# Optimization experiments

Measured on AMD Instinct MI355X. Metric: run time of the kernel, lower is better.

The kernel has to match this reference:

```python
"""Hybrid bidirectional encoder layer (parallel gated GLA + differential-attention branches).

Inputs : x_prompt (BATCH, SEQ, D_MODEL), x_sample (DEC_BATCH, DEC_SEQ, D_MODEL),
         c_prompt (BATCH, D_MODEL), c_sample (DEC_BATCH, D_MODEL), shared weights.
Outputs: (y_prompt (BATCH, SEQ, D_MODEL), y_sample (DEC_BATCH, DEC_SEQ, D_MODEL)).

Per layer: adaLN-modulated RMSNorm -> one combined input projection whose columns
feed (A) bidirectional chunked gated linear attention (GLA) with low-rank
forget gates and (B) bidirectional differential softmax attention with rotary
positions; each branch output is multiplied by its SiLU gate path, projected to
D_MODEL, merged by per-channel sigmoid gates, passed through one output
projection, scaled by the adaLN gate and added to the residual. A final RMSNorm
follows the trunk.
"""
import math
import jax, jax.numpy as jnp
from jax import lax
import numpy as np

D_MODEL = 1024
BATCH = 1
SEQ = 16384
DEPTH = 1
DEC_BATCH = 8
DEC_SEQ = 4096

GLA_HEADS = 4
GLA_DK = D_MODEL // 2
GLA_DV = D_MODEL
GLA_HK = GLA_DK // GLA_HEADS
GLA_HV = GLA_DV // GLA_HEADS
GLA_RANK = 16
GLA_LOGIT_NORM = 16.0
GLA_CHUNK = 64
DIFF_HEAD_DIM = 64
DIFF_HEADS = D_MODEL // (2 * DIFF_HEAD_DIM)
DIFF_QK = DIFF_HEADS * 2 * DIFF_HEAD_DIM
DIFF_DV = DIFF_HEADS * 2 * DIFF_HEAD_DIM
ROPE_THETA = 10000.0
Q_BLOCK = 128
EPS = 1e-6

SPLIT_SIZES = (GLA_DK, GLA_DK, GLA_DV, GLA_DV, 2 * GLA_RANK,
               DIFF_QK, DIFF_QK, DIFF_DV, DIFF_DV, D_MODEL, D_MODEL)
IN_COLS = sum(SPLIT_SIZES)


def rms_norm(x, gain):
    xf = x.astype(jnp.float32)
    y = xf * lax.rsqrt(jnp.mean(xf * xf, axis=-1, keepdims=True) + EPS)
    return y.astype(x.dtype) * gain


def rope(x):
    L, d = x.shape[1], x.shape[-1]
    half = d // 2
    inv = 1.0 / (ROPE_THETA ** (jnp.arange(half, dtype=jnp.float32) / half))
    ang = jnp.arange(L, dtype=jnp.float32)[:, None] * inv[None, :]
    cos = jnp.cos(ang)[None, :, None, None, :]
    sin = jnp.sin(ang)[None, :, None, None, :]
    xf = x.astype(jnp.float32)
    x1, x2 = xf[..., :half], xf[..., half:]
    out = jnp.concatenate([x1 * cos - x2 * sin, x1 * sin + x2 * cos], axis=-1)
    return out.astype(x.dtype)


def gla_chunk_step(state, inp):
    q, k, v, g = inp
    C = q.shape[-2]
    b = jnp.cumsum(g, axis=-2)
    o_inter = jnp.einsum('zbhcd,zbhde->zbhce', q * jnp.exp(b), state)
    causal = jnp.tril(jnp.ones((C, C), dtype=bool))
    rel = b[..., :, None, :] - b[..., None, :, :]
    decay = jnp.exp(jnp.where(causal[:, :, None], rel, -jnp.inf))
    scores = jnp.einsum('zbhid,zbhjd,zbhijd->zbhij', q, k, decay)
    o = o_inter + jnp.einsum('zbhij,zbhje->zbhie', scores, v)
    b_last = b[..., -1:, :]
    state = (jnp.exp(b_last[..., 0, :])[..., None] * state
             + jnp.einsum('zbhcd,zbhce->zbhde', k * jnp.exp(b_last - b), v))
    return state, o


def bidirectional_gla(q, k, v, g_fwd, g_bwd):
    B, L, H, dk = q.shape
    dv = v.shape[-1]
    n = L // GLA_CHUNK
    flip = lambda t: jnp.flip(t, axis=1)

    def to_chunks(fwd, bwd):
        t = jnp.stack([fwd, bwd], axis=0).astype(jnp.float32)
        t = t.reshape(2, B, n, GLA_CHUNK, H, t.shape[-1])
        return t.transpose(2, 0, 1, 4, 3, 5)

    xs = (to_chunks(q, flip(q)), to_chunks(k, flip(k)),
          to_chunks(v, flip(v)), to_chunks(g_fwd, flip(g_bwd)))
    state0 = jnp.zeros((2, B, H, dk, dv), jnp.float32)
    _, o = lax.scan(gla_chunk_step, state0, xs)
    o = o.transpose(1, 2, 0, 4, 3, 5).reshape(2, B, L, H, dv)
    return (o[0] + flip(o[1])).astype(v.dtype)


def diff_attention(q, k, v, lam):
    B, L, H, _, d = q.shape
    nb = L // Q_BLOCK
    scale = d ** -0.5
    qb = q.reshape(B, nb, Q_BLOCK, H, 2, d).transpose(1, 0, 2, 3, 4, 5)

    def block(qblk):
        s = jnp.einsum('bqhzd,bkhzd->bhzqk', qblk, k,
                       preferred_element_type=jnp.float32) * scale
        p = jax.nn.softmax(s, axis=-1)
        p = p[:, :, 0] - lam * p[:, :, 1]
        return jnp.einsum('bhqk,bkhe->bqhe', p.astype(v.dtype), v)

    o = lax.map(block, qb)
    return o.transpose(1, 0, 2, 3, 4).reshape(B, L, H, 2 * d)


def encoder_layer(x, c, lam_init, w_ada, b_ada, norm_gain, w_in, w_alpha, b_alpha,
                  gla_norm_gain, lambda_q, lambda_k, diff_norm_gain,
                  w_bo_gla, w_bo_diff, w_out):
    B, L, _ = x.shape
    mod = jax.nn.silu(c) @ w_ada + b_ada
    shift, scale, gate = jnp.split(mod, 3, axis=-1)
    h = rms_norm(x, norm_gain) * (1.0 + scale[:, None, :]) + shift[:, None, :]

    proj = h @ w_in
    points = np.cumsum(SPLIT_SIZES)[:-1].tolist()
    (a_q, a_k, a_v, a_z, a_low, d_q, d_k, d_v, d_z, m_gla, m_diff) = jnp.split(proj, points, axis=-1)

    q = (a_q * (GLA_HK ** -0.5)).reshape(B, L, GLA_HEADS, GLA_HK)
    k = a_k.reshape(B, L, GLA_HEADS, GLA_HK)
    v = a_v.reshape(B, L, GLA_HEADS, GLA_HV)
    low = a_low.reshape(B, L, 2, GLA_RANK)
    logits = jnp.einsum('blzr,zrk->blzk', low, w_alpha) + b_alpha
    log_alpha = jax.nn.log_sigmoid(logits.astype(jnp.float32)) / GLA_LOGIT_NORM
    g_fwd = log_alpha[:, :, 0].reshape(B, L, GLA_HEADS, GLA_HK)
    g_bwd = log_alpha[:, :, 1].reshape(B, L, GLA_HEADS, GLA_HK)
    o_gla = bidirectional_gla(q, k, v, g_fwd, g_bwd)
    o_gla = rms_norm(o_gla, gla_norm_gain).reshape(B, L, GLA_DV) * jax.nn.silu(a_z)
    y_gla = o_gla @ w_bo_gla

    lq = lambda_q.astype(jnp.float32)
    lk = lambda_k.astype(jnp.float32)
    lam = jnp.exp(jnp.sum(lq[0] * lk[0])) - jnp.exp(jnp.sum(lq[1] * lk[1])) + lam_init
    dq = rope(d_q.reshape(B, L, DIFF_HEADS, 2, DIFF_HEAD_DIM))
    dk = rope(d_k.reshape(B, L, DIFF_HEADS, 2, DIFF_HEAD_DIM))
    dv = d_v.reshape(B, L, DIFF_HEADS, 2 * DIFF_HEAD_DIM)
    o_diff = diff_attention(dq, dk, dv, lam)
    o_diff = rms_norm(o_diff, diff_norm_gain) * (1.0 - lam_init)
    o_diff = o_diff.reshape(B, L, DIFF_DV) * jax.nn.silu(d_z)
    y_diff = o_diff @ w_bo_diff

    merged = jax.nn.sigmoid(m_gla) * y_gla + jax.nn.sigmoid(m_diff) * y_diff
    return x + gate[:, None, :] * (merged @ w_out)


def setup_inputs(seed: int = 0) -> dict:
    key = jax.random.key(seed)
    ks = jax.random.split(key, 20)
    f32 = jnp.float32
    nrm = lambda k, shape, s: jax.random.normal(k, shape, f32) * s
    return {
        "x_prompt": nrm(ks[0], (BATCH, SEQ, D_MODEL), 1.0),
        "x_sample": nrm(ks[1], (DEC_BATCH, DEC_SEQ, D_MODEL), 1.0),
        "c_prompt": nrm(ks[2], (BATCH, D_MODEL), 1.0),
        "c_sample": nrm(ks[3], (DEC_BATCH, D_MODEL), 1.0),
        "w_ada": nrm(ks[4], (DEPTH, D_MODEL, 3 * D_MODEL), D_MODEL ** -0.5),
        "b_ada": nrm(ks[5], (DEPTH, 3 * D_MODEL), 0.01),
        "norm_gain": 1.0 + nrm(ks[6], (DEPTH, D_MODEL), 0.01),
        "w_in": nrm(ks[7], (DEPTH, D_MODEL, IN_COLS), D_MODEL ** -0.5),
        "w_alpha": nrm(ks[8], (DEPTH, 2, GLA_RANK, GLA_DK), GLA_RANK ** -0.5),
        "b_alpha": nrm(ks[9], (DEPTH, 2, GLA_DK), 0.1),
        "gla_norm_gain": 1.0 + nrm(ks[10], (DEPTH, GLA_HV), 0.01),
        "lambda_q": nrm(ks[11], (DEPTH, 2, DIFF_HEAD_DIM), 0.1),
        "lambda_k": nrm(ks[12], (DEPTH, 2, DIFF_HEAD_DIM), 0.1),
        "diff_norm_gain": 1.0 + nrm(ks[13], (DEPTH, 2 * DIFF_HEAD_DIM), 0.01),
        "w_bo_gla": nrm(ks[14], (DEPTH, GLA_DV, D_MODEL), GLA_DV ** -0.5),
        "w_bo_diff": nrm(ks[15], (DEPTH, DIFF_DV, D_MODEL), DIFF_DV ** -0.5),
        "w_out": nrm(ks[16], (DEPTH, D_MODEL, D_MODEL), D_MODEL ** -0.5),
        "final_gain": 1.0 + nrm(ks[17], (D_MODEL,), 0.01),
    }


def reference(x_prompt, x_sample, c_prompt, c_sample, w_ada, b_ada, norm_gain, w_in,
              w_alpha, b_alpha, gla_norm_gain, lambda_q, lambda_k, diff_norm_gain,
              w_bo_gla, w_bo_diff, w_out, final_gain):
    def trunk(x, c):
        for layer in range(DEPTH):
            lam_init = 0.8 - 0.6 * math.exp(-0.3 * layer)
            x = encoder_layer(x, c, lam_init, w_ada[layer], b_ada[layer], norm_gain[layer],
                              w_in[layer], w_alpha[layer], b_alpha[layer],
                              gla_norm_gain[layer], lambda_q[layer], lambda_k[layer],
                              diff_norm_gain[layer], w_bo_gla[layer], w_bo_diff[layer],
                              w_out[layer])
        return rms_norm(x, final_gain)

    y_prompt = trunk(x_prompt, c_prompt)
    y_sample = trunk(x_sample, c_sample)
    return (y_prompt, y_sample)
```

## Files before the change

### kernel.hip

```cpp
#include <hip/hip_runtime.h>
#include <hip/hip_cooperative_groups.h>
#include <cstdio>
#include <cstdint>
namespace cg = cooperative_groups;

#ifndef COOP
#define COOP 1
#endif

typedef unsigned short bf16_t;
using bf16x8 = __attribute__((ext_vector_type(8))) short;
using s16x4  = __attribute__((ext_vector_type(4))) short;
using f32x16 = __attribute__((ext_vector_type(16))) float;
using f32x4  = __attribute__((ext_vector_type(4))) float;
using f32x2  = __attribute__((ext_vector_type(2))) float;
using u32x4  = __attribute__((ext_vector_type(4))) unsigned;
using u32x2  = __attribute__((ext_vector_type(2))) unsigned;

constexpr int DM = 1024, LP = 16384, LS = 4096, NSEQ = 9, NTOK = LP + 8 * LS;
constexpr int INC = 9248;
constexpr int NP1 = 5248;
constexpr int NP3 = 4096;
constexpr float EPS = 1e-6f;

constexpr size_t SZ_HALF = (size_t)NTOK * 512 * 2;
constexpr size_t SZ_FULL = (size_t)NTOK * 1024 * 2;
constexpr size_t OFF_GQ = 0, OFF_GK = OFF_GQ + SZ_HALF, OFF_GV = OFF_GK + SZ_HALF, OFF_DQ = OFF_GV + SZ_FULL, OFF_DK = OFF_DQ + SZ_FULL, OFF_DV = OFF_DK + SZ_FULL;
constexpr size_t OFF_LOW = OFF_DV + SZ_FULL, SZ_LOW = (size_t)NTOK * 32 * 4;
constexpr size_t OFF_WP1 = OFF_LOW + SZ_LOW, OFF_WP3 = OFF_WP1 + (size_t)NP1 * 1024 * 2, OFF_WG = OFF_WP3 + (size_t)NP3 * 1024 * 2;
constexpr size_t OFF_WD = OFF_WG + 2097152, OFF_WO = OFF_WD + 2097152, OFF_MOD = OFF_WO + 2097152;
constexpr size_t OFF_ROPE = OFF_MOD + (size_t)NSEQ * 3072 * 4, OFF_MISC = OFF_ROPE + 65536, WS_NEED = OFF_MISC + 4096;
constexpr size_t OFF_H3 = OFF_GQ, OFF_OGN = OFF_GV, OFF_A2 = OFF_DK, OFF_A3 = OFF_DV, OFF_MRG = OFF_GV;

constexpr int LDS_BYTES = 106 * 1024, NTHR = 512;
__shared__ __attribute__((aligned(16))) char g_lds[LDS_BYTES];
#define NOINL __forceinline__

struct Params {
  const float *x_prompt, *x_sample, *c_prompt, *c_sample, *w_ada, *b_ada, *norm_gain, *w_in, *w_alpha, *b_alpha, *gla_norm_gain, *lambda_q, *lambda_k,
      *diff_norm_gain, *w_bo_gla, *w_bo_diff, *w_out, *final_gain;
  float* out; char* ws;
};

typedef __bf16 bf16n2 __attribute__((ext_vector_type(2)));
__device__ __forceinline__ unsigned cvtpk(float lo, float hi) { const f32x2 v = {lo, hi}; const bf16n2 b = __builtin_convertvector(v, bf16n2); return __builtin_bit_cast(unsigned, b); }
__device__ __forceinline__ bf16_t f2bf(float x) { return (bf16_t)(cvtpk(x, 0.f) & 0xffffu); }
__device__ __forceinline__ float bf2f(bf16_t v) { return __uint_as_float((unsigned)v << 16); }
__device__ __forceinline__ float bflo(unsigned w) { return __uint_as_float(w << 16); }
__device__ __forceinline__ float bfhi(unsigned w) { return __uint_as_float(w & 0xffff0000u); }
__device__ __forceinline__ int crow(int r, int hi) { return (r & 3) + 8 * (r >> 2) + 4 * hi; }
__device__ __forceinline__ float siluf(float x) { return x * __builtin_amdgcn_rcpf(1.f + __expf(-x)); }
__device__ __forceinline__ float sigmf(float x) { return __builtin_amdgcn_rcpf(1.f + __expf(-x)); }
__device__ __forceinline__ int seq_of_row(int row) { return row < LP ? 0 : 1 + ((row - LP) >> 12); }
__device__ __forceinline__ int seq_base(int s) { return s == 0 ? 0 : LP + (s - 1) * LS; }
__device__ __forceinline__ int seq_len(int s) { return s == 0 ? LP : LS; }
__device__ __forceinline__ const float* xrow(const Params& p, int row) { return row < LP ? p.x_prompt + (size_t)row * DM : p.x_sample + (size_t)(row - LP) * DM; }

__device__ void sincos_d(double a, double& s, double& c) {
  const double n = rint(a * 0.63661977236758134308);
  double y = a - n * 1.5707963267341256; y -= n * 6.077100506506192e-11;
  const double y2 = y * y;
  double sp = 1.0 / 355687428096000.0;
  sp = sp * y2 - 1.0 / 1307674368000.0; sp = sp * y2 + 1.0 / 6227020800.0; sp = sp * y2 - 1.0 / 39916800.0; sp = sp * y2 + 1.0 / 362880.0;
  sp = sp * y2 - 1.0 / 5040.0; sp = sp * y2 + 1.0 / 120.0; sp = sp * y2 - 1.0 / 6.0; sp = sp * y2 + 1.0; sp *= y;
  double cp = 1.0 / 20922789888000.0;
  cp = cp * y2 - 1.0 / 87178291200.0; cp = cp * y2 + 1.0 / 479001600.0; cp = cp * y2 - 1.0 / 3628800.0; cp = cp * y2 + 1.0 / 40320.0;
  cp = cp * y2 - 1.0 / 720.0; cp = cp * y2 + 1.0 / 24.0; cp = cp * y2 - 0.5; cp = cp * y2 + 1.0;
  const int q = ((int)n) & 3;
  s = (q == 0) ? sp : (q == 1) ? cp : (q == 2) ? -sp : -cp;
  c = (q == 0) ? cp : (q == 1) ? -sp : (q == 2) ? -cp : sp;
}

constexpr int P0_MOD_TASKS = 192;
constexpr int T_WP1 = NP1 / 64  , T_WP3 = NP3 / 64  , T_SQ = 16;
constexpr int P0_TR_TILES = (T_WP1 + T_WP3 + 3 * T_SQ) * 16;
constexpr int P0_TASKS = P0_MOD_TASKS + P0_TR_TILES + 1 + 16;

__device__ void p0_mod_task(const Params& p, int t, char* lds) {
  float* sc = (float*)lds;
  float* red = (float*)(lds + 36864);
  const int tid = threadIdx.x;
  for (int i = tid; i < NSEQ * 1024; i += NTHR) { const int s = i >> 10, k = i & 1023; const float c = s == 0 ? p.c_prompt[k] : p.c_sample[(s - 1) * 1024 + k]; sc[i] = siluf(c); }
  __syncthreads();
  const int col = tid & 15, kp = tid >> 4, n = t * 16 + col;
  float acc[NSEQ];
#pragma unroll
  for (int s = 0; s < NSEQ; ++s) acc[s] = 0.f;
  for (int kk = 0; kk < 32; ++kk) { const int k = kp * 32 + kk; const float w = p.w_ada[(size_t)k * 3072 + n];
#pragma unroll
    for (int s = 0; s < NSEQ; ++s) acc[s] += sc[s * 1024 + k] * w; }
#pragma unroll
  for (int s = 0; s < NSEQ; ++s) red[(kp * NSEQ + s) * 16 + col] = acc[s];
  __syncthreads();
  if (tid < NSEQ * 16) { const int s = tid >> 4, c2 = tid & 15; float a = p.b_ada[t * 16 + c2];
    for (int q = 0; q < 32; ++q) a += red[(q * NSEQ + s) * 16 + c2];
    ((float*)(p.ws + OFF_MOD))[s * 3072 + t * 16 + c2] = a; }
  __syncthreads();
}

__device__ void p0_tr_tile(const float* src, int ld, int c0, int nvalid, bf16_t* dst, int n0, int k0, char* lds) {
  bf16_t* tile = (bf16_t*)lds;
  const int tid = threadIdx.x, kr = tid >> 4, c4 = (tid & 15) * 4;
#pragma unroll
  for (int i = 0; i < 2; ++i) { const int k = kr + 32 * i; f32x4 v = {0.f, 0.f, 0.f, 0.f};
    if (c4 < nvalid) v = *(const f32x4*)(src + (size_t)(k0 + k) * ld + c0 + c4);
    tile[(c4 + 0) * 72 + k] = f2bf(v[0]); tile[(c4 + 1) * 72 + k] = f2bf(v[1]); tile[(c4 + 2) * 72 + k] = f2bf(v[2]); tile[(c4 + 3) * 72 + k] = f2bf(v[3]); }
  __syncthreads();
  { const int n = tid >> 3, kq = (tid & 7) * 8;
    const u32x4 a = *(const u32x4*)(tile + n * 72 + kq);
    bf16_t* d = dst + (size_t)(n0 + n) * 1024 + k0 + kq; *(u32x4*)d = a; }
  __syncthreads();
}

__device__ NOINL void phase0(const Params& p) {
  char* lds = g_lds;
  for (int t = blockIdx.x; t < P0_TASKS; t += gridDim.x) {
    if (t < P0_MOD_TASKS) { p0_mod_task(p, t, lds); continue; }
    int u = t - P0_MOD_TASKS;
    if (u < P0_TR_TILES) {
      const int kt = u & 15; int ct = u >> 4;
      if (ct < T_WP1) { const int n0 = ct * 64; int c0, nv = 64;
        if (n0 < 2048) c0 = n0; else if (n0 < 5120) c0 = 3104 + (n0 - 2048); else if (n0 < 5184) { c0 = 3072; nv = 32; } else { c0 = 0; nv = 0; }
        p0_tr_tile(p.w_in, INC, c0, nv, (bf16_t*)(p.ws + OFF_WP1), n0, kt * 64, lds); continue; }
      ct -= T_WP1;
      if (ct < T_WP3) { const int n0 = ct * 64; const int c0 = n0 < 1024 ? 2048 + n0 : n0 < 2048 ? 6176 + (n0 - 1024) : 7200 + (n0 - 2048);
        p0_tr_tile(p.w_in, INC, c0, 64, (bf16_t*)(p.ws + OFF_WP3), n0, kt * 64, lds); continue; }
      ct -= T_WP3;
      const int which = ct >> 4, n0 = (ct & 15) * 64;
      const float* src = which == 0 ? p.w_bo_gla : which == 1 ? p.w_bo_diff : p.w_out;
      bf16_t* dst = (bf16_t*)(p.ws + (which == 0 ? OFF_WG : which == 1 ? OFF_WD : OFF_WO));
      p0_tr_tile(src, 1024, n0, 64, dst, n0, kt * 64, lds); continue;
    }
    u -= P0_TR_TILES;
    if (u == 0) {
      if (threadIdx.x == 0) { float a = 0.f, b = 0.f; for (int i = 0; i < 64; ++i) { a += p.lambda_q[i] * p.lambda_k[i]; b += p.lambda_q[64 + i] * p.lambda_k[64 + i]; }
        float* misc = (float*)(p.ws + OFF_MISC); misc[0] = expf(a) - expf(b) + 0.2f; for (int q = 0; q < 8; ++q) ((unsigned*)misc)[64 + q * 32] = 0u; ((unsigned*)misc)[512] = 0u; }
      continue; }
    u -= 1;
    { const int idx = u * NTHR + threadIdx.x, tab = idx >> 12, a = (idx >> 5) & 127, i = idx & 31;
      double inv = 1.0; for (int q = 0; q < i; ++q) inv *= 0.7498942093324558;
      const double ang = (tab == 0 ? 128.0 * (double)a : (double)a) * inv; double s, c; sincos_d(ang, s, c);
      ((f32x2*)(p.ws + OFF_ROPE))[idx] = (f32x2){(float)c, (float)s}; }
  }
}

template <bool WITH_OGN>
__device__ NOINL void phase_h(const Params& p, bf16_t* hdst) {
  const int lane = threadIdx.x & 63, wid = threadIdx.x >> 6;
  const float* mod = (const float*)(p.ws + OFF_MOD);
  int scur = -1; f32x4 ca[4], cb[4];
  f32x4 gg0 = {0.f, 0.f, 0.f, 0.f}, gg1 = gg0;
  if constexpr (WITH_OGN) { gg0 = *(const f32x4*)(p.gla_norm_gain + ((lane * 8) & 255)); gg1 = *(const f32x4*)(p.gla_norm_gain + ((lane * 8) & 255) + 4); }
  for (int row = blockIdx.x * 8 + wid; row < NTOK; row += gridDim.x * 8) {
    const float* x = xrow(p, row); const int s = seq_of_row(row);
    f32x4 v[4]; float ss = 0.f;
#pragma unroll
    for (int i = 0; i < 4; ++i) { v[i] = __builtin_nontemporal_load((const f32x4*)(x + i * 256 + lane * 4)); ss += v[i][0] * v[i][0] + v[i][1] * v[i][1] + v[i][2] * v[i][2] + v[i][3] * v[i][3]; }
#pragma unroll
    for (int m = 1; m < 64; m <<= 1) ss += __shfl_xor(ss, m);
    const float rstd = rsqrtf(ss * (1.f / 1024.f) + EPS);
    if (s != scur) { scur = s;
#pragma unroll
      for (int i = 0; i < 4; ++i) { const int c = i * 256 + lane * 4;
        const f32x4 g = *(const f32x4*)(p.norm_gain + c), sh = *(const f32x4*)(mod + s * 3072 + c), sc = *(const f32x4*)(mod + s * 3072 + 1024 + c);
        ca[i] = g * (1.f + sc); cb[i] = sh; } }
#pragma unroll
    for (int i = 0; i < 4; ++i) { const int c = i * 256 + lane * 4;
      const f32x4 h = v[i] * rstd * ca[i] + cb[i];
      u32x2 w; w.x = cvtpk(h[0], h[1]); w.y = cvtpk(h[2], h[3]); *(u32x2*)(hdst + (size_t)row * DM + c) = w; }
    if constexpr (WITH_OGN) {
      const bf16_t* of = (const bf16_t*)p.out + (size_t)row * DM; const bf16_t* ob = of + (size_t)NTOK * DM;
      bf16_t* ogn = (bf16_t*)(p.ws + OFF_OGN) + (size_t)row * DM;
#pragma unroll
      for (int i = 0; i < 2; ++i) { const int c = i * 512 + lane * 8;
        const u32x4 a = *(const u32x4*)(of + c), b = *(const u32x4*)(ob + c); float o[8]; float q = 0.f;
#pragma unroll
        for (int e = 0; e < 4; ++e) { o[2 * e] = bflo(a[e]) + bflo(b[e]); o[2 * e + 1] = bfhi(a[e]) + bfhi(b[e]); q += o[2 * e] * o[2 * e] + o[2 * e + 1] * o[2 * e + 1]; }
#pragma unroll
        for (int m = 1; m < 32; m <<= 1) q += __shfl_xor(q, m);
        const float r = rsqrtf(q * (1.f / 256.f) + EPS);
        const f32x4 g0 = gg0, g1 = gg1;
        u32x4 w; w.x = cvtpk(o[0] * r * g0[0], o[1] * r * g0[1]); w.y = cvtpk(o[2] * r * g0[2], o[3] * r * g0[3]);
        w.z = cvtpk(o[4] * r * g1[0], o[5] * r * g1[1]); w.w = cvtpk(o[6] * r * g1[2], o[7] * r * g1[3]);
        *(u32x4*)(ogn + c) = w; }
    }
  }
}
// ... 180 lines not shown
        x = __builtin_amdgcn_mfma_f32_16x16x32_bf16(la, B1, x, 0, 0, 0); x = __builtin_amdgcn_mfma_f32_16x16x32_bf16(la, B2, x, 0, 0, 0);
        float sc4[4]; float run = 0.f;
#pragma unroll
        for (int r = 0; r < 4; ++r) { const float lg = x[r]; run += (fminf(lg, 0.f) - __logf(1.f + __expf(-fabsf(lg)))) * 0.0625f; sc4[r] = run; }
        float inc = run; float u = __shfl_up(inc, 16); if (g4 >= 1) inc += u; u = __shfl_up(inc, 32); if (g4 >= 2) inc += u;
        const float ex = carry + (inc - run);
#pragma unroll
        for (int r = 0; r < 4; ++r) bb[jb * 4 + r] = ex + sc4[r];
        carry += __shfl(inc, 48 + n16);
      }
      const float eblast = __expf(carry); const int d = wid * 16 + n16;
      if (g4 == 0) ((float*)(lds + GDEC))[d] = eblast;
#pragma unroll
      for (int jb = 0; jb < 4; ++jb) { float kh[4];
#pragma unroll
        for (int r = 0; r < 4; ++r) { const int j = jb * 16 + g4 * 4 + r; const float b = bb[jb * 4 + r], e1 = __expf(b), e2 = __expf(-b);
          bf16_t* qp = (bf16_t*)(lds + GQT + j * QROW + d * 2); bf16_t* kp = (bf16_t*)(lds + GKT + j * QROW + d * 2);
          const float qv = bf2f(*qp), kv = bf2f(*kp); *qp = f2bf(qv * e1); const float kt = kv * e2; *kp = f2bf(kt); kh[r] = kt * eblast; }
        u32x2 w = {cvtpk(kh[0], kh[1]), cvtpk(kh[2], kh[3])};
        *(u32x2*)(lds + GKH + d * HROW + (jb * 16 + g4 * 4) * 2) = w; }
    }
    __syncthreads();
    {
      const int ib = wid >> 1;
      bf16x8 aq[4];
#pragma unroll
      for (int ks = 0; ks < 4; ++ks) aq[ks] = *(const bf16x8*)(lds + GQT + (ib * 16 + n16) * QROW + (ks * 32 + g4 * 8) * 2);
#pragma unroll
      for (int jj = 0; jj < 2; ++jj) { const int jb = (wid & 1) * 2 + jj; f32x4 a = {0.f, 0.f, 0.f, 0.f};
        if (jb <= ib) {
#pragma unroll
          for (int ks = 0; ks < 4; ++ks) { const bf16x8 bk = *(const bf16x8*)(lds + GKT + (jb * 16 + n16) * QROW + (ks * 32 + g4 * 8) * 2);
            a = __builtin_amdgcn_mfma_f32_16x16x32_bf16(aq[ks], bk, a, 0, 0, 0); } }
#pragma unroll
        for (int r = 0; r < 4; ++r) { float v = a[r]; if (jb == ib && n16 > g4 * 4 + r) v = 0.f;
          *(bf16_t*)(lds + GSC + (ib * 16 + g4 * 4 + r) * HROW + (jb * 16 + n16) * 2) = f2bf(v); } }
    }
    __syncthreads();
    {
      bf16x8 sb[2][4];
#pragma unroll
      for (int nb = 0; nb < 2; ++nb)
#pragma unroll
        for (int ks = 0; ks < 4; ++ks) { u32x4 w; w.x = cvtpk(S[nb][2 * ks][0], S[nb][2 * ks][1]); w.y = cvtpk(S[nb][2 * ks][2], S[nb][2 * ks][3]);
          w.z = cvtpk(S[nb][2 * ks + 1][0], S[nb][2 * ks + 1][1]); w.w = cvtpk(S[nb][2 * ks + 1][2], S[nb][2 * ks + 1][3]); sb[nb][ks] = *(bf16x8*)&w; }
      bf16x8 vf[2][2];
#pragma unroll
      for (int nb = 0; nb < 2; ++nb)
#pragma unroll
        for (int k2 = 0; k2 < 2; ++k2) vf[nb][k2] = *(const bf16x8*)(lds + GVT + (wid * 32 + nb * 16 + n16) * HROW + (k2 * 32 + g4 * 8) * 2);
      const size_t r0 = (size_t)(base + GLA_TOK0(c));
#pragma unroll
      for (int ib = 0; ib < 4; ++ib) { f32x4 o[2] = {{0.f, 0.f, 0.f, 0.f}, {0.f, 0.f, 0.f, 0.f}};
#pragma unroll
        for (int ks = 0; ks < 4; ++ks) { const char* qp = lds + GQT + (ib * 16 + n16) * QROW + (ks * 32 + g4 * 4) * 2;
          const u32x2 lo = *(const u32x2*)qp, hi2 = *(const u32x2*)(qp + 32); u32x4 w = {lo.x, lo.y, hi2.x, hi2.y}; const bf16x8 a = *(bf16x8*)&w;
          o[0] = __builtin_amdgcn_mfma_f32_16x16x32_bf16(sb[0][ks], a, o[0], 0, 0, 0); o[1] = __builtin_amdgcn_mfma_f32_16x16x32_bf16(sb[1][ks], a, o[1], 0, 0, 0); }
#pragma unroll
        for (int k2 = 0; k2 < 2; ++k2) { const bf16x8 a = *(const bf16x8*)(lds + GSC + (ib * 16 + n16) * HROW + (k2 * 32 + g4 * 8) * 2);
          o[0] = __builtin_amdgcn_mfma_f32_16x16x32_bf16(vf[0][k2], a, o[0], 0, 0, 0); o[1] = __builtin_amdgcn_mfma_f32_16x16x32_bf16(vf[1][k2], a, o[1], 0, 0, 0); }
        { const int j = ib * 16 + n16; const size_t row = r0 + (dir ? 63 - j : j);
          u32x2 w0 = {cvtpk(o[0][0], o[0][1]), cvtpk(o[0][2], o[0][3])}, w1 = {cvtpk(o[1][0], o[1][1]), cvtpk(o[1][2], o[1][3])};
          *(u32x2*)(OUT + row * DM + g4 * 4) = w0; *(u32x2*)(OUT + row * DM + 16 + g4 * 4) = w1; } }
      const float* dec = (const float*)(lds + GDEC);
#pragma unroll
      for (int b = 0; b < 8; ++b) { const f32x4 dc = *(const f32x4*)(dec + b * 16 + g4 * 4);
        S[0][b] = S[0][b] * dc; S[1][b] = S[1][b] * dc;
#pragma unroll
        for (int k2 = 0; k2 < 2; ++k2) { const bf16x8 a = *(const bf16x8*)(lds + GKH + (b * 16 + n16) * HROW + (k2 * 32 + g4 * 8) * 2);
          S[0][b] = __builtin_amdgcn_mfma_f32_16x16x32_bf16(a, vf[0][k2], S[0][b], 0, 0, 0); S[1][b] = __builtin_amdgcn_mfma_f32_16x16x32_bf16(a, vf[1][k2], S[1][b], 0, 0, 0); } }
    }
  }
  __syncthreads();
#undef GLA_LOAD
#undef GLA_TOK0
}

constexpr int SHM_V = 16384, SHM_K = 16384, ATT_LDS = 2 * SHM_V + 2 * SHM_K + 8 * 512;
#define KSWZ(row, colB) ((row) * 256 + ((colB) ^ (((row) & 15) << 4)))
#define SBAR() __builtin_amdgcn_sched_barrier(0)
constexpr float ATT_SCALE = 0.125f, ATT_THR = 8.f;
constexpr float ATT_THR2 = ATT_THR * 1.4426950408889634f;
__device__ __forceinline__ void partialSM(f32x16& p0, f32x16& p1, float& m_reg, float& alpha, f32x16& negv, bool first) {
  float tmax = p0[0];
#pragma unroll
  for (int r = 1; r < 16; ++r) tmax = fmaxf(tmax, p0[r]);
#pragma unroll
  for (int r = 0; r < 16; ++r) tmax = fmaxf(tmax, p1[r]);
  { auto rr = __builtin_amdgcn_permlane32_swap(__float_as_uint(tmax), __float_as_uint(tmax), false, false); tmax = fmaxf(__uint_as_float(rr[0]), __uint_as_float(rr[1])); }
  alpha = 1.f;
  if (__builtin_expect(first || !__all(tmax <= ATT_THR2), 0)) {
    const float d = first ? tmax : fmaxf(tmax, 0.f);
    if (!first) alpha = __builtin_amdgcn_exp2f(-d);
    m_reg += d;
#pragma unroll
    for (int r = 0; r < 16; ++r) { p0[r] -= d; p1[r] -= d; negv[r] = -m_reg; }
  }
#pragma unroll
  for (int r = 0; r < 16; ++r) { p0[r] = __builtin_amdgcn_exp2f(p0[r]); p1[r] = __builtin_amdgcn_exp2f(p1[r]); }
}
__device__ __forceinline__ void finishSM(const f32x16& p0, const f32x16& p1, float alpha, float& l_reg, bf16x8& pa0, bf16x8& pa1, bf16x8& pa2, bf16x8& pa3) {
  float ps = 0.f;
#pragma unroll
  for (int r = 0; r < 16; ++r) ps += p0[r] + p1[r];
  { auto rr = __builtin_amdgcn_permlane32_swap(__float_as_uint(ps), __float_as_uint(ps), false, false); ps = __uint_as_float(rr[0]) + __uint_as_float(rr[1]); }
  l_reg = l_reg * alpha + ps;
#define PK4(P, BASE, OUTV) do { unsigned a0 = cvtpk(P[BASE + 0], P[BASE + 1]), a1 = cvtpk(P[BASE + 2], P[BASE + 3]);   \
    unsigned b0 = cvtpk(P[BASE + 4], P[BASE + 5]), b1 = cvtpk(P[BASE + 6], P[BASE + 7]);                              \
    auto r0 = __builtin_amdgcn_permlane32_swap(a0, b0, false, false); auto r1 = __builtin_amdgcn_permlane32_swap(a1, b1, false, false); \
    u32x4 w = {r0[0], r1[0], r0[1], r1[1]}; OUTV = *reinterpret_cast<bf16x8*>(&w); } while (0)
  PK4(p0, 0, pa0); PK4(p0, 8, pa1); PK4(p1, 0, pa2); PK4(p1, 8, pa3);
#undef PK4
}
__device__ __forceinline__ void qkt(f32x16& p0, f32x16& p1, const char* Ks, const bf16x8* qr, int r32, int hi, int z, const f32x16& negv) {
  p0 = negv; p1 = negv;
#pragma unroll
  for (int d0 = 0; d0 < 4; ++d0) { const int cb = ((z * 4 + d0) * 16 + hi * 8) * 2;
    const bf16x8 b0 = *reinterpret_cast<const bf16x8*>(Ks + KSWZ(r32, cb)); const bf16x8 b1 = *reinterpret_cast<const bf16x8*>(Ks + KSWZ(32 + r32, cb));
    p0 = __builtin_amdgcn_mfma_f32_32x32x16_bf16(b0, qr[d0], p0, 0, 0, 0); p1 = __builtin_amdgcn_mfma_f32_32x32x16_bf16(b1, qr[d0], p1, 0, 0, 0); }
}
__device__ __forceinline__ int v_st(int k, int c) { const int kk = (k & ~0xC) | ((k & 4) << 1) | ((k & 8) >> 1); return ((kk >> 3) * 4 + (c >> 5)) * 512 + ((kk & 7) * 32 + (c & 31)) * 2; }
__device__ __forceinline__ int v_rd_base(int lane) { return ((lane & 3) << 3) | (((lane >> 2) & 3) << 6) | (((lane >> 4) & 1) << 5) | (((lane >> 5) & 1) << 8); }
constexpr int v_rd_off(int d0, int ks, int half) { return d0 * 512 + ks * 4096 + half * 2048; }
template <int OFF> __device__ __forceinline__ s16x4 tr_read(int vb) { s16x4 r; asm volatile("ds_read_b64_tr_b16 %0, %1 offset:%2" : "=&v"(r) : "v"(vb), "i"(OFF) : "memory"); return r; }
struct VFrag { s16x4 l0, h0, l1, h1, l2, h2, l3, h3; };
template <int D0> __device__ __forceinline__ void pv_read(VFrag& f, int vb) {
  f.l0 = tr_read<v_rd_off(D0, 0, 0)>(vb); f.h0 = tr_read<v_rd_off(D0, 0, 1)>(vb); f.l1 = tr_read<v_rd_off(D0, 1, 0)>(vb); f.h1 = tr_read<v_rd_off(D0, 1, 1)>(vb);
  f.l2 = tr_read<v_rd_off(D0, 2, 0)>(vb); f.h2 = tr_read<v_rd_off(D0, 2, 1)>(vb); f.l3 = tr_read<v_rd_off(D0, 3, 0)>(vb); f.h3 = tr_read<v_rd_off(D0, 3, 1)>(vb);
}
__device__ __forceinline__ void pv_mma(f32x16& od, const VFrag& f, bf16x8 pa0, bf16x8 pa1, bf16x8 pa2, bf16x8 pa3) {
#define PKV(L, H) (bf16x8){L[0], L[1], L[2], L[3], H[0], H[1], H[2], H[3]}
  od = __builtin_amdgcn_mfma_f32_32x32x16_bf16(pa0, PKV(f.l0, f.h0), od, 0, 0, 0);
  od = __builtin_amdgcn_mfma_f32_32x32x16_bf16(pa1, PKV(f.l1, f.h1), od, 0, 0, 0);
  od = __builtin_amdgcn_mfma_f32_32x32x16_bf16(pa2, PKV(f.l2, f.h2), od, 0, 0, 0);
  od = __builtin_amdgcn_mfma_f32_32x32x16_bf16(pa3, PKV(f.l3, f.h3), od, 0, 0, 0);
#undef PKV
}
__device__ __forceinline__ void pv_d0(f32x16* o, int vb, bf16x8 pa0, bf16x8 pa1, bf16x8 pa2, bf16x8 pa3) {
  VFrag fa, fb;
  pv_read<0>(fa, vb);
  pv_read<1>(fb, vb); asm volatile("s_waitcnt lgkmcnt(8)" ::: "memory"); SBAR();
  pv_mma(o[0], fa, pa0, pa1, pa2, pa3); SBAR();
  pv_read<2>(fa, vb); asm volatile("s_waitcnt lgkmcnt(8)" ::: "memory"); SBAR();
  pv_mma(o[1], fb, pa0, pa1, pa2, pa3); SBAR();
  pv_read<3>(fb, vb); asm volatile("s_waitcnt lgkmcnt(8)" ::: "memory"); SBAR();
  pv_mma(o[2], fa, pa0, pa1, pa2, pa3); SBAR();
  asm volatile("s_waitcnt lgkmcnt(0)" ::: "memory"); SBAR();
  pv_mma(o[3], fb, pa0, pa1, pa2, pa3);
}

__device__ __forceinline__ void attn_item(const bf16_t* Qb, const bf16_t* Kh, const bf16_t* Vh, bf16_t* Ob, int seq, char* lds, float lam, const float* gain) {
  int tid_ = threadIdx.x; asm volatile("" : "+v"(tid_));
  const int tid = tid_, wid = __builtin_amdgcn_readfirstlane(tid >> 6), lane = tid & 63, r32 = lane & 31, hi = lane >> 5, qg = wid >> 1, z = wid & 1;
  char* V_lds = lds; char* K_lds = lds + 3 * SHM_V;
  float* wsf = (float*)(lds + 3 * SHM_V + 2 * SHM_K) + wid * 128; float* al_l = wsf; float* li = wsf + 32;
  float m = 0.f, l = 0.f; f32x16 o[4]; bf16x8 qr[4]; f32x16 negv;
#pragma unroll
  for (int r = 0; r < 16; ++r) negv[r] = 0.f;
#pragma unroll
  for (int d = 0; d < 4; ++d)
#pragma unroll
    for (int r = 0; r < 16; ++r) o[d][r] = 0.f;
  const bf16_t* Qw = Qb + (size_t)(qg * 32 + r32) * 128 + z * 64 + hi * 8;
#pragma unroll
  for (int d0 = 0; d0 < 4; ++d0) qr[d0] = *(const bf16x8*)(Qw + d0 * 16);
  const int sr = tid >> 4, sc = (tid & 15) * 8;
  const int vb0 = (int)(uintptr_t)V_lds + v_rd_base(lane);
  bf16x8 sv[2], sk[2];
#define LOADKV(SK, SV, k0) do { _Pragma("unroll") for (int i = 0; i < 2; ++i) { SK[i] = *(const bf16x8*)(Kh + (size_t)((k0) + sr + 32 * i) * 128 + sc); SV[i] = *(const bf16x8*)(Vh + (size_t)((k0) + sr + 32 * i) * 128 + sc); } } while (0)
#define WRITEKV(SK, SV, kb, vb) do { _Pragma("unroll") for (int i = 0; i < 2; ++i) { *(bf16x8*)(K_lds + (kb) * SHM_K + KSWZ(sr + 32 * i, sc * 2)) = SK[i]; *(bf16x8*)(V_lds + (vb) * SHM_V + v_st(sr + 32 * i, sc)) = SV[i]; } } while (0)
  const int NT = seq >> 6;
  const bool late = wid >= 4;
  bf16x8 pa0, pa1, pa2, pa3;
  bf16x8 skB[2], svB[2];
#define ATT_INTERVAL(j, kb, vcur, vprev) do { \
    if (late && (j) > 0) { pv_d0(o, vb0 + (vprev) * SHM_V, pa0, pa1, pa2, pa3); SBAR(); } \
    { f32x16 p0, p1; float al; \
      qkt(p0, p1, K_lds + (kb) * SHM_K, qr, r32, hi, z, negv); \
      partialSM(p0, p1, m, al, negv, (j) == 0); \
      SBAR(); \
      if (__any(al < 1.f)) { if (hi == 0) al_l[r32] = al; asm volatile("s_waitcnt lgkmcnt(0)" ::: "memory"); \
        _Pragma("unroll") for (int r = 0; r < 16; ++r) { const float f = al_l[crow(r, hi)]; _Pragma("unroll") for (int d = 0; d < 4; ++d) o[d][r] *= f; } } \
      finishSM(p0, p1, al, l, pa0, pa1, pa2, pa3); SBAR(); } \
    if (!late) { pv_d0(o, vb0 + (vcur) * SHM_V, pa0, pa1, pa2, pa3); SBAR(); } } while (0)
  __syncthreads();
  LOADKV(sk, sv, 0); WRITEKV(sk, sv, 0, 0);
  LOADKV(sk, sv, 64); LOADKV(skB, svB, 128);
  __syncthreads();
  int vcur = 0;
  for (int j = 0; j < NT; j += 2) {
    { const int vnext = vcur == 2 ? 0 : vcur + 1, vprev = vcur == 0 ? 2 : vcur - 1;
      SBAR();
      ATT_INTERVAL(j, 0, vcur, vprev);
      WRITEKV(sk, sv, 1, vnext);
      if (j + 3 < NT) LOADKV(sk, sv, (j + 3) * 64);
      __syncthreads();
      vcur = vnext; }
    { const int vnext = vcur == 2 ? 0 : vcur + 1, vprev = vcur == 0 ? 2 : vcur - 1;
      SBAR();
      ATT_INTERVAL(j + 1, 1, vcur, vprev);
      if (j + 2 < NT) { WRITEKV(skB, svB, 0, vnext); if (j + 4 < NT) LOADKV(skB, svB, (j + 4) * 64); }
      __syncthreads();
      vcur = vnext; }
  }
#undef ATT_INTERVAL
  if (late) { const int vlast = vcur == 0 ? 2 : vcur - 1; pv_d0(o, vb0 + vlast * SHM_V, pa0, pa1, pa2, pa3); }
  __syncthreads();
  if (hi == 0) li[r32] = l;
  asm volatile("s_waitcnt lgkmcnt(0)" ::: "memory");
  float* xch = (float*)lds + qg * 4096;
  if (z == 1) {
#pragma unroll
    for (int r = 0; r < 16; ++r) { const int rr = crow(r, hi); const float f = lam / li[rr];
#pragma unroll
      for (int d = 0; d < 4; ++d) xch[rr * 128 + d * 32 + r32] = o[d][r] * f; }
  }
  __syncthreads();
  if (z == 0) {
    float g4v[4];
#pragma unroll
    for (int d = 0; d < 4; ++d) g4v[d] = gain[d * 32 + r32] * 0.8f;
#pragma unroll
    for (int r = 0; r < 16; ++r) { const int rr = crow(r, hi); const float i0 = 1.f / li[rr]; float q = 0.f;
#pragma unroll
      for (int d = 0; d < 4; ++d) { const float v = o[d][r] * i0 - xch[rr * 128 + d * 32 + r32]; o[d][r] = v; q += v * v; }
#pragma unroll
      for (int mm = 1; mm < 32; mm <<= 1) q += __shfl_xor(q, mm);
      const float rs = rsqrtf(q * (1.f / 128.f) + EPS);
      bf16_t* orow = Ob + (size_t)(qg * 32 + rr) * 128 + r32;
#pragma unroll
      for (int d = 0; d < 4; ++d) orow[d * 32] = f2bf(o[d][r] * rs * g4v[d]); }
  }
#undef LOADKV
#undef WRITEKV
}

constexpr int XQ_GP = 1, XQ_AP = 128, XQ_GS = 8, XQ_AS = 256, XQ_ITEMS = XQ_GP + XQ_AP + XQ_GS + XQ_AS;
__device__ __forceinline__ unsigned xcc_id() { return (unsigned)__builtin_amdgcn_s_getreg((3 << 11) | 20) & 0xFu; }
__device__ NOINL void phase2(const Params& p) {
  char* lds = g_lds;
  unsigned* qctr = (unsigned*)(p.ws + OFF_MISC) + 64;
  const float lam = ((const float*)(p.ws + OFF_MISC))[0];
  int* slot = (int*)(lds + LDS_BYTES - 64);
  const int x0 = (int)(xcc_id() & 7u);
  for (int xi = 0; xi < 8; ++xi) {
    const int x = (x0 + xi) & 7;
    for (;;) {
      __syncthreads();
      if (threadIdx.x == 0) *slot = (int)atomicAdd(qctr + x * 32, 1u);
      __syncthreads();
      int it = *slot;
      if (it >= XQ_ITEMS) break;
      bool is_gla; int s, a1, a2;
      if (it < XQ_GP) { const int g = x * XQ_GP + it; is_gla = true; s = 0; a1 = g >> 1; a2 = g & 1; }
      else if ((it -= XQ_GP) < XQ_AP) { is_gla = false; s = 0; a1 = x; a2 = it; }
      else if ((it -= XQ_AP) < XQ_GS) { const int g = x * XQ_GS + it; is_gla = true; s = 1 + (g >> 3); const int r = g & 7; a1 = r >> 1; a2 = r & 1; }
      else { it -= XQ_GS; is_gla = false; s = 1 + (it >> 5); a1 = x; a2 = it & 31; }
      if (is_gla) gla_item(p, s, a1, a2, lds);
      else { const size_t sb = ((size_t)a1 * NTOK + seq_base(s)) * 128, qo = sb + (size_t)(a2 * 128) * 128;
        attn_item((const bf16_t*)(p.ws + OFF_DQ) + qo, (const bf16_t*)(p.ws + OFF_DK) + sb, (const bf16_t*)(p.ws + OFF_DV) + sb, (bf16_t*)(p.ws + OFF_DQ) + qo, seq_len(s), lds, lam, p.diff_norm_gain); }
    }
  }
}

__device__ NOINL void phase3a(const Params& p) {
  char* lds = g_lds;
  int tid_ = threadIdx.x; asm volatile("" : "+v"(tid_));
  const int tid = tid_, lane = tid & 63, wid = tid >> 6, wm = wid >> 1, wn = wid & 1, c32 = lane & 31, hi = lane >> 5;
  const bf16_t* H = (const bf16_t*)(p.ws + OFF_H3); const bf16_t* W = (const bf16_t*)(p.ws + OFF_WP3);
  constexpr int NT = 16;
  for (int rr = 0;; ++rr) {
    int mt, nt; if (!patch_tile(rr, NT, mt, nt)) break;
    const int m0 = mt * 256, n0 = nt * 128;
    f32x16 acc[2][2]; zero_acc(acc);
    gemm_tile<true>(H + (size_t)m0 * DM, DM, W + (size_t)n0 * DM, DM, DM, lds, acc);
    const int rw = m0 + wm * 64, cw = (n0 & 1023) + wn * 64, seg = nt >> 3;
    const bf16_t* src = (const bf16_t*)(p.ws + (seg == 0 ? OFF_OGN : OFF_DQ));
    bf16_t* dst = seg == 0 ? (bf16_t*)(p.ws + OFF_A2) : seg == 1 ? (bf16_t*)(p.ws + OFF_A3) : seg == 2 ? (bf16_t*)p.out : (bf16_t*)p.out + (size_t)NTOK * DM;
#pragma unroll
    for (int mi = 0; mi < 2; ++mi)
#pragma unroll
      for (int ni = 0; ni < 2; ++ni)
#pragma unroll
        for (int g = 0; g < 4; ++g) {
          if (seg < 2) { const int tok = rw + mi * 32 + c32, col = cw + ni * 32 + 8 * g + 4 * hi;
            const u32x2 sv = *(const u32x2*)(src + (seg == 0 ? (size_t)tok * DM + col : ((size_t)(col >> 7) * NTOK + tok) * 128 + (col & 127)));
            acc[mi][ni][4 * g] = bflo(sv.x) * siluf(acc[mi][ni][4 * g]); acc[mi][ni][4 * g + 1] = bfhi(sv.x) * siluf(acc[mi][ni][4 * g + 1]);
            acc[mi][ni][4 * g + 2] = bflo(sv.y) * siluf(acc[mi][ni][4 * g + 2]); acc[mi][ni][4 * g + 3] = bfhi(sv.y) * siluf(acc[mi][ni][4 * g + 3]); }
          else {
#pragma unroll
            for (int e = 0; e < 4; ++e) acc[mi][ni][4 * g + e] = sigmf(acc[mi][ni][4 * g + e]); } }
    store_rows_bf16(acc, dst, DM, rw, cw, c32, hi);
  }
}
__device__ NOINL void phase3bc(const Params& p) {
  char* lds = g_lds;
  int tid_ = threadIdx.x; asm volatile("" : "+v"(tid_));
  const int tid = tid_, lane = tid & 63, wid = tid >> 6, wm = wid >> 1, wn = wid & 1, c32 = lane & 31, hi = lane >> 5;
  const bf16_t* A2 = (const bf16_t*)(p.ws + OFF_A2); const bf16_t* A3 = (const bf16_t*)(p.ws + OFF_A3);
  const bf16_t* SG = (const bf16_t*)p.out; const bf16_t* SD = SG + (size_t)NTOK * DM; bf16_t* MR = (bf16_t*)(p.ws + OFF_MRG);
  for (int rr = 0;; ++rr) {
    int mt, nt; if (!patch_tile(rr, 8, mt, nt)) break;
    const int m0 = mt * 256, n0 = nt * 128;
    const bf16_t* H3 = (const bf16_t*)(p.ws + OFF_H3) + (size_t)m0 * DM; const bf16_t* WM = (const bf16_t*)(p.ws + OFF_WP3) + (size_t)(2048 + n0) * DM;
    const int rw = m0 + wm * 64, cw = n0 + wn * 64;
    f32x16 a1[2][2]; unsigned tg[2][2][8], sd[2][2][8];
    zero_acc(a1); gemm_tile<true>(H3, DM, WM, DM, DM, lds, a1);
#pragma unroll
    for (int mi = 0; mi < 2; ++mi)
#pragma unroll
      for (int ni = 0; ni < 2; ++ni)
#pragma unroll
        for (int q = 0; q < 8; ++q) tg[mi][ni][q] = cvtpk(sigmf(a1[mi][ni][2 * q]), sigmf(a1[mi][ni][2 * q + 1]));
    zero_acc(a1); gemm_tile<true>(A2 + (size_t)m0 * DM, DM, (const bf16_t*)(p.ws + OFF_WG) + (size_t)n0 * DM, DM, DM, lds, a1);
#pragma unroll
    for (int mi = 0; mi < 2; ++mi)
#pragma unroll
      for (int ni = 0; ni < 2; ++ni)
#pragma unroll
        for (int q = 0; q < 8; ++q) tg[mi][ni][q] = cvtpk(bflo(tg[mi][ni][q]) * a1[mi][ni][2 * q], bfhi(tg[mi][ni][q]) * a1[mi][ni][2 * q + 1]);
    zero_acc(a1); gemm_tile<true>(H3, DM, WM + (size_t)1024 * DM, DM, DM, lds, a1);
#pragma unroll
    for (int mi = 0; mi < 2; ++mi)
#pragma unroll
      for (int ni = 0; ni < 2; ++ni)
#pragma unroll
        for (int q = 0; q < 8; ++q) sd[mi][ni][q] = cvtpk(sigmf(a1[mi][ni][2 * q]), sigmf(a1[mi][ni][2 * q + 1]));
    zero_acc(a1); gemm_tile<true>(A3 + (size_t)m0 * DM, DM, (const bf16_t*)(p.ws + OFF_WD) + (size_t)n0 * DM, DM, DM, lds, a1);
#pragma unroll
    for (int mi = 0; mi < 2; ++mi)
#pragma unroll
      for (int ni = 0; ni < 2; ++ni)
#pragma unroll
        for (int q = 0; q < 8; ++q) { a1[mi][ni][2 * q] = bflo(tg[mi][ni][q]) + bflo(sd[mi][ni][q]) * a1[mi][ni][2 * q]; a1[mi][ni][2 * q + 1] = bfhi(tg[mi][ni][q]) + bfhi(sd[mi][ni][q]) * a1[mi][ni][2 * q + 1]; }
    store_rows_bf16(a1, MR, DM, rw, cw, c32, hi);
  }
}
__device__ NOINL void phase3d(const Params& p) {
  char* lds = g_lds;
  int tid_ = threadIdx.x; asm volatile("" : "+v"(tid_));
  const int tid = tid_, lane = tid & 63, wid = tid >> 6, wm = wid >> 1, wn = wid & 1, c32 = lane & 31, hi = lane >> 5;
  const bf16_t* MR = (const bf16_t*)(p.ws + OFF_MRG); const float* mod = (const float*)(p.ws + OFF_MOD);
  for (int rr = 0;; ++rr) {
    int mt, nt; if (!patch_tile(rr, 8, mt, nt)) break;
    const int m0 = mt * 256, n0 = nt * 128;
    f32x16 acc[2][2]; zero_acc(acc);
    gemm_tile<true>(MR + (size_t)m0 * DM, DM, (const bf16_t*)(p.ws + OFF_WO) + (size_t)n0 * DM, DM, DM, lds, acc);
    const int rw = m0 + wm * 64, cw = n0 + wn * 64, s = seq_of_row(m0);
#pragma unroll
    for (int ni = 0; ni < 2; ++ni)
#pragma unroll
      for (int g = 0; g < 4; ++g) { const int col = cw + ni * 32 + 8 * g + 4 * hi; const f32x4 gt = *(const f32x4*)(mod + s * 3072 + 2048 + col);
#pragma unroll
        for (int mi = 0; mi < 2; ++mi) { const int row = rw + mi * 32 + c32; const f32x4 xv = *(const f32x4*)(xrow(p, row) + col);
          const f32x4 av = {acc[mi][ni][4 * g], acc[mi][ni][4 * g + 1], acc[mi][ni][4 * g + 2], acc[mi][ni][4 * g + 3]};
          *(f32x4*)(p.out + (size_t)row * DM + col) = xv + gt * av; } }
  }
}
__device__ NOINL void phase3e(const Params& p) {
  const int lane = threadIdx.x & 63, wid = threadIdx.x >> 6;
  f32x4 fg[4];
#pragma unroll
  for (int i = 0; i < 4; ++i) fg[i] = *(const f32x4*)(p.final_gain + i * 256 + lane * 4);
  for (int row = blockIdx.x * 8 + wid; row < NTOK; row += gridDim.x * 8) {
    float* o = p.out + (size_t)row * DM; f32x4 v[4]; float ss = 0.f;
#pragma unroll
    for (int i = 0; i < 4; ++i) { v[i] = *(const f32x4*)(o + i * 256 + lane * 4); ss += v[i][0] * v[i][0] + v[i][1] * v[i][1] + v[i][2] * v[i][2] + v[i][3] * v[i][3]; }
#pragma unroll
    for (int m = 1; m < 64; m <<= 1) ss += __shfl_xor(ss, m);
    const float rstd = rsqrtf(ss * (1.f / 1024.f) + EPS);
#pragma unroll
    for (int i = 0; i < 4; ++i) *(f32x4*)(o + i * 256 + lane * 4) = v[i] * rstd * fg[i];
  }
}

constexpr int NPHASE = 9;
__device__ __forceinline__ void gbar(unsigned* ctr, unsigned& epoch) {
  __syncthreads();
  if (threadIdx.x == 0) {
    epoch += gridDim.x;
    __builtin_amdgcn_fence(__ATOMIC_RELEASE, "agent");
    __hip_atomic_fetch_add(ctr, 1u, __ATOMIC_RELAXED, __HIP_MEMORY_SCOPE_AGENT);
    while (__hip_atomic_load(ctr, __ATOMIC_RELAXED, __HIP_MEMORY_SCOPE_AGENT) < epoch) __builtin_amdgcn_s_sleep(1);
    __builtin_amdgcn_fence(__ATOMIC_ACQUIRE, "agent");
  }
  __syncthreads();
}
// ... 46 lines not shown
```

Baseline: 5.291 ms.

## Stream attention K/V tiles via direct global-to-LDS loads with deeper ring buffers

```diff
diff --git a/kernel.hip b/kernel.hip
--- a/kernel.hip
+++ b/kernel.hip
@@ -32,7 +32,7 @@
 constexpr size_t OFF_ROPE = OFF_MOD + (size_t)NSEQ * 3072 * 4, OFF_MISC = OFF_ROPE + 65536, WS_NEED = OFF_MISC + 4096;
 constexpr size_t OFF_H3 = OFF_GQ, OFF_OGN = OFF_GV, OFF_A2 = OFF_DK, OFF_A3 = OFF_DV, OFF_MRG = OFF_GV;
 
-constexpr int LDS_BYTES = 106 * 1024, NTHR = 512;
+constexpr int LDS_BYTES = 152 * 1024, NTHR = 512;
 __shared__ __attribute__((aligned(16))) char g_lds[LDS_BYTES];
 #define NOINL __forceinline__
 
@@ -519,8 +519,8 @@
 __device__ __forceinline__ void attn_item(const bf16_t* Qb, const bf16_t* Kh, const bf16_t* Vh, bf16_t* Ob, int seq, char* lds, float lam, const float* gain) {
   int tid_ = threadIdx.x; asm volatile("" : "+v"(tid_));
   const int tid = tid_, wid = __builtin_amdgcn_readfirstlane(tid >> 6), lane = tid & 63, r32 = lane & 31, hi = lane >> 5, qg = wid >> 1, z = wid & 1;
-  char* V_lds = lds; char* K_lds = lds + 3 * SHM_V;
-  float* wsf = (float*)(lds + 3 * SHM_V + 2 * SHM_K) + wid * 128; float* al_l = wsf; float* li = wsf + 32;
+  char* V_lds = lds; char* K_lds = lds + 5 * SHM_V;
+  float* wsf = (float*)(lds + 5 * SHM_V + 4 * SHM_K) + wid * 128; float* al_l = wsf; float* li = wsf + 32;
   float m = 0.f, l = 0.f; f32x16 o[4]; bf16x8 qr[4]; f32x16 negv;
 #pragma unroll
   for (int r = 0; r < 16; ++r) negv[r] = 0.f;
@@ -531,16 +531,20 @@
   const bf16_t* Qw = Qb + (size_t)(qg * 32 + r32) * 128 + z * 64 + hi * 8;
 #pragma unroll
   for (int d0 = 0; d0 < 4; ++d0) qr[d0] = *(const bf16x8*)(Qw + d0 * 16);
-  const int sr = tid >> 4, sc = (tid & 15) * 8;
   const int vb0 = (int)(uintptr_t)V_lds + v_rd_base(lane);
-  bf16x8 sv[2], sk[2];
-#define LOADKV(SK, SV, k0) do { _Pragma("unroll") for (int i = 0; i < 2; ++i) { SK[i] = *(const bf16x8*)(Kh + (size_t)((k0) + sr + 32 * i) * 128 + sc); SV[i] = *(const bf16x8*)(Vh + (size_t)((k0) + sr + 32 * i) * 128 + sc); } } while (0)
-#define WRITEKV(SK, SV, kb, vb) do { _Pragma("unroll") for (int i = 0; i < 2; ++i) { *(bf16x8*)(K_lds + (kb) * SHM_K + KSWZ(sr + 32 * i, sc * 2)) = SK[i]; *(bf16x8*)(V_lds + (vb) * SHM_V + v_st(sr + 32 * i, sc)) = SV[i]; } } while (0)
+  int koff[2], voff[2];
+#pragma unroll
+  for (int i = 0; i < 2; ++i) { const int row = wid * 8 + i * 4 + (lane >> 4), lc = (lane & 15) ^ (row & 15); koff[i] = row * 128 + lc * 8;
+    const int u = wid * 128 + i * 64 + lane, st = u >> 5, wi = u & 31, kk = (st >> 2) * 8 + (wi >> 2), c = (st & 3) * 32 + (wi & 3) * 8;
+    const int k = (kk & ~0xC) | ((kk & 4) << 1) | ((kk & 8) >> 1); voff[i] = k * 128 + c; }
+#define DMA_TILE(t, kslot, vslot) do { const bf16_t* kp_ = Kh + (size_t)(t) * 8192; const bf16_t* vp_ = Vh + (size_t)(t) * 8192; \
+    _Pragma("unroll") for (int i = 0; i < 2; ++i) __builtin_amdgcn_global_load_lds((const unsigned*)(kp_ + koff[i]), (unsigned*)(K_lds + (kslot) * SHM_K + (wid * 8 + i * 4) * 256), 16, 0, 0); \
+    _Pragma("unroll") for (int i = 0; i < 2; ++i) __builtin_amdgcn_global_load_lds((const unsigned*)(vp_ + voff[i]), (unsigned*)(V_lds + (vslot) * SHM_V + (wid * 128 + i * 64) * 16), 16, 0, 0); } while (0)
+#define RAW_BARRIER() do { asm volatile("s_waitcnt lgkmcnt(0)" ::: "memory"); __builtin_amdgcn_s_barrier(); asm volatile("" ::: "memory"); } while (0)
   const int NT = seq >> 6;
   const bool late = wid >= 4;
   bf16x8 pa0, pa1, pa2, pa3;
-  bf16x8 skB[2], svB[2];
-#define ATT_INTERVAL(j, kb, vcur, vprev) do { \
+#define ATT_INTERVAL(j, kb, vcur, vprev, MID) do { \
     if (late && (j) > 0) { pv_d0(o, vb0 + (vprev) * SHM_V, pa0, pa1, pa2, pa3); SBAR(); } \
     { f32x16 p0, p1; float al; \
       qkt(p0, p1, K_lds + (kb) * SHM_K, qr, r32, hi, z, negv); \
@@ -548,30 +552,21 @@
       SBAR(); \
       if (__any(al < 1.f)) { if (hi == 0) al_l[r32] = al; asm volatile("s_waitcnt lgkmcnt(0)" ::: "memory"); \
         _Pragma("unroll") for (int r = 0; r < 16; ++r) { const float f = al_l[crow(r, hi)]; _Pragma("unroll") for (int d = 0; d < 4; ++d) o[d][r] *= f; } } \
-      finishSM(p0, p1, al, l, pa0, pa1, pa2, pa3); SBAR(); } \
+      finishSM(p0, p1, al, l, pa0, pa1, pa2, pa3); SBAR(); MID; SBAR(); } \
     if (!late) { pv_d0(o, vb0 + (vcur) * SHM_V, pa0, pa1, pa2, pa3); SBAR(); } } while (0)
   __syncthreads();
-  LOADKV(sk, sv, 0); WRITEKV(sk, sv, 0, 0);
-  LOADKV(sk, sv, 64); LOADKV(skB, svB, 128);
-  __syncthreads();
-  int vcur = 0;
-  for (int j = 0; j < NT; j += 2) {
-    { const int vnext = vcur == 2 ? 0 : vcur + 1, vprev = vcur == 0 ? 2 : vcur - 1;
-      SBAR();
-      ATT_INTERVAL(j, 0, vcur, vprev);
-      WRITEKV(sk, sv, 1, vnext);
-      if (j + 3 < NT) LOADKV(sk, sv, (j + 3) * 64);
-      __syncthreads();
-      vcur = vnext; }
-    { const int vnext = vcur == 2 ? 0 : vcur + 1, vprev = vcur == 0 ? 2 : vcur - 1;
-      SBAR();
-      ATT_INTERVAL(j + 1, 1, vcur, vprev);
-      if (j + 2 < NT) { WRITEKV(skB, svB, 0, vnext); if (j + 4 < NT) LOADKV(skB, svB, (j + 4) * 64); }
-      __syncthreads();
-      vcur = vnext; }
+  DMA_TILE(0, 0, 0); DMA_TILE(1, 1, 1); DMA_TILE(2, 2, 2);
+  asm volatile("s_waitcnt vmcnt(8)" ::: "memory"); RAW_BARRIER();
+  int vcur = 0, vprev = 4, vis = 3;
+  for (int j = 0; j < NT; ++j) {
+    SBAR();
+    ATT_INTERVAL(j, j & 3, vcur, vprev, { if (j + 3 < NT) DMA_TILE(j + 3, (j + 3) & 3, vis); });
+    if (j + 3 < NT) asm volatile("s_waitcnt vmcnt(8)" ::: "memory"); else if (j + 2 < NT) asm volatile("s_waitcnt vmcnt(4)" ::: "memory"); else asm volatile("s_waitcnt vmcnt(0)" ::: "memory");
+    RAW_BARRIER();
+    vprev = vcur; vcur = vcur == 4 ? 0 : vcur + 1; vis = vis == 4 ? 0 : vis + 1;
   }
 #undef ATT_INTERVAL
-  if (late) { const int vlast = vcur == 0 ? 2 : vcur - 1; pv_d0(o, vb0 + vlast * SHM_V, pa0, pa1, pa2, pa3); }
+  if (late) { pv_d0(o, vb0 + vprev * SHM_V, pa0, pa1, pa2, pa3); }
   __syncthreads();
   if (hi == 0) li[r32] = l;
   asm volatile("s_waitcnt lgkmcnt(0)" ::: "memory");
@@ -598,8 +593,8 @@
 #pragma unroll
       for (int d = 0; d < 4; ++d) orow[d * 32] = f2bf(o[d][r] * rs * g4v[d]); }
   }
-#undef LOADKV
-#undef WRITEKV
+#undef DMA_TILE
+#undef RAW_BARRIER
 }
 
 constexpr int XQ_GP = 1, XQ_AP = 128, XQ_GS = 8, XQ_AS = 256, XQ_ITEMS = XQ_GP + XQ_AP + XQ_GS + XQ_AS;
```

Measured after the change: 5.162 ms. -2.4%, faster.
